# Kernel tuning notes

Measured on AMD Instinct MI355X. Metric: run time of the kernel, lower is better.

Reference implementation:

```python
"""Hybrid bidirectional encoder trunk: two interleaved layers.

Layer i uses token mixer (i mod 2): 0 -> multi-head latent attention (MLA, low-rank
compressed q / kv with a decoupled shared rotary key), 1 -> grouped-query attention
(GQA) with per-head QK RMSNorm and 2-D axial rotary positions. In every layer the
active token mixer runs in parallel with a 4-head cross-attention head group into
256 memory tokens; both groups read ONE combined input projection and are merged by
concatenation into ONE output projection. Each layer then applies a dense SwiGLU FFN.
All attention is bidirectional (no masks).

Inputs:  x (BATCH, SEQ, D_MODEL) float32, mem (BATCH, 256, D_MODEL) float32, weights.
Output:  (BATCH, SEQ, D_MODEL)
"""
import jax, jax.numpy as jnp
from jax import lax

D_MODEL = 1024
BATCH = 8
SEQ = 8192
DEPTH = 2

GRID_W = 64
ROPE_THETA = 10000.0
Q_BLOCK = 128
EPS = 1e-6
N_MIXERS = 2

N_MEM = 256
MEM_HEADS = 4
MEM_HEAD_DIM = 128
MEM_W = MEM_HEADS * MEM_HEAD_DIM

MLA_HEADS = 8
MLA_Q_RANK = 384
MLA_KV_RANK = 256
MLA_NOPE = 128
MLA_ROPE = 64
MLA_V = 128
MLA_IN_W = MLA_Q_RANK + MLA_KV_RANK + MLA_ROPE

GQA_HEADS = 8
GQA_KV_HEADS = 2
GQA_HEAD_DIM = 128
GQA_Q_W = GQA_HEADS * GQA_HEAD_DIM
GQA_KV_W = GQA_KV_HEADS * GQA_HEAD_DIM
GQA_IN_W = GQA_Q_W + 2 * GQA_KV_W

MIX_W = MLA_HEADS * MLA_V + MEM_W

D_FF = -(-8 * D_MODEL // (3 * 256)) * 256


def _rmsnorm(x, g):
    x32 = x.astype(jnp.float32)
    y = x32 * lax.rsqrt(jnp.mean(x32 * x32, axis=-1, keepdims=True) + EPS)
    return (y * g.astype(jnp.float32)).astype(x.dtype)


def _axial_rope_tables(seq, dim, dtype):
    """cos/sin for 2-D axial rotary: first dim/2 dims -> row, last dim/2 -> column."""
    rows = seq // GRID_W
    row = jnp.repeat(jnp.arange(rows, dtype=jnp.float32), GRID_W)
    col = jnp.tile(jnp.arange(GRID_W, dtype=jnp.float32), rows)
    axis_dim = dim // 2
    inv = ROPE_THETA ** (-jnp.arange(0, axis_dim, 2, dtype=jnp.float32) / axis_dim)
    ang_r = row[:, None] * inv
    ang_c = col[:, None] * inv
    tabs = (jnp.cos(ang_r), jnp.sin(ang_r), jnp.cos(ang_c), jnp.sin(ang_c))
    return tuple(t[:, None, :].astype(dtype) for t in tabs)


def _rope_1d(x, cos, sin):
    x1, x2 = jnp.split(x, 2, axis=-1)
    return jnp.concatenate([x1 * cos - x2 * sin, x2 * cos + x1 * sin], axis=-1)


def _apply_axial_rope(x, tabs):
    cos_r, sin_r, cos_c, sin_c = tabs
    xr, xc = jnp.split(x, 2, axis=-1)
    return jnp.concatenate([_rope_1d(xr, cos_r, sin_r), _rope_1d(xc, cos_c, sin_c)], axis=-1)


def _blocked_attention(q_parts, k_parts, v, scale):
    """Bidirectional softmax attention swept over 128-query blocks.

    q_parts: list of (B,S,H,d_i); k_parts: list of (B,S,Hk,d_i) or (B,S,d_i) (shared over heads);
    v: (B,S,Hk,Dv); H = Hk * G, query head h uses kv head h // G. Returns (B,S,H,Dv).
    """
    B, S, Hk, Dv = v.shape
    H = q_parts[0].shape[2]
    G = H // Hk
    nb = S // Q_BLOCK
    qb = tuple(q.reshape(B, nb, Q_BLOCK, Hk, G, q.shape[-1]).transpose(1, 0, 2, 3, 4, 5)
               for q in q_parts)

    def one_block(qs):
        s = None
        for qp, kp in zip(qs, k_parts):
            eq = 'bqkgd,bskd->bkgqs' if kp.ndim == 4 else 'bqkgd,bsd->bkgqs'
            t = jnp.einsum(eq, qp, kp, preferred_element_type=jnp.float32)
            s = t if s is None else s + t
        p = jax.nn.softmax(s * scale, axis=-1).astype(v.dtype)
        return jnp.einsum('bkgqs,bskd->bqkgd', p, v)

    out = lax.map(one_block, qb)
    return out.transpose(1, 0, 2, 3, 4, 5).reshape(B, S, H, Dv)


def _mla_mixer(p, q_a_norm, w_q_b, kv_a_norm, w_kv_b, q_norm, k_norm, rope):
    B, S, _ = p.shape
    c_q = p[..., :MLA_Q_RANK]
    c_kv = p[..., MLA_Q_RANK:MLA_Q_RANK + MLA_KV_RANK]
    k_pe = p[..., MLA_Q_RANK + MLA_KV_RANK:]
    q = (_rmsnorm(c_q, q_a_norm) @ w_q_b).reshape(B, S, MLA_HEADS, MLA_NOPE + MLA_ROPE)
    kv = (_rmsnorm(c_kv, kv_a_norm) @ w_kv_b).reshape(B, S, MLA_HEADS, MLA_NOPE + MLA_V)
    q_nope = _rmsnorm(q[..., :MLA_NOPE], q_norm[:MLA_NOPE])
    q_pe = _apply_axial_rope(_rmsnorm(q[..., MLA_NOPE:], q_norm[MLA_NOPE:]), rope)
    k_nope = _rmsnorm(kv[..., :MLA_NOPE], k_norm[:MLA_NOPE])
    v = kv[..., MLA_NOPE:]
    k_pe = _apply_axial_rope(_rmsnorm(k_pe, k_norm[MLA_NOPE:])[:, :, None, :], rope)[:, :, 0, :]
    out = _blocked_attention([q_nope, q_pe], [k_nope, k_pe], v,
                             (MLA_NOPE + MLA_ROPE) ** -0.5)
    return out.reshape(B, S, MLA_HEADS * MLA_V)


def _gqa_mixer(p, q_norm, k_norm, rope):
    B, S, _ = p.shape
    q = p[..., :GQA_Q_W].reshape(B, S, GQA_HEADS, GQA_HEAD_DIM)
    k = p[..., GQA_Q_W:GQA_Q_W + GQA_KV_W].reshape(B, S, GQA_KV_HEADS, GQA_HEAD_DIM)
    v = p[..., GQA_Q_W + GQA_KV_W:].reshape(B, S, GQA_KV_HEADS, GQA_HEAD_DIM)
    q = _apply_axial_rope(_rmsnorm(q, q_norm), rope)
    k = _apply_axial_rope(_rmsnorm(k, k_norm), rope)
    out = _blocked_attention([q], [k], v, GQA_HEAD_DIM ** -0.5)
    return out.reshape(B, S, GQA_Q_W)


def _memory_attention(q, mem_n, w_kv, q_norm, k_norm):
    B, S, _ = q.shape
    M = mem_n.shape[1]
    q = _rmsnorm(q.reshape(B, S, MEM_HEADS, MEM_HEAD_DIM), q_norm)
    kv = (mem_n @ w_kv).reshape(B, M, 2, MEM_HEADS, MEM_HEAD_DIM)
    k = _rmsnorm(kv[:, :, 0], k_norm)
    v = kv[:, :, 1]
    s = jnp.einsum('bqhd,bmhd->bhqm', q, k, preferred_element_type=jnp.float32)
    p = jax.nn.softmax(s * (MEM_HEAD_DIM ** -0.5), axis=-1).astype(v.dtype)
    return jnp.einsum('bhqm,bmhd->bqhd', p, v).reshape(B, S, MEM_W)


def _swiglu(h, w_gate_up, w_down):
    gu = h @ w_gate_up
    g, u = gu[..., :D_FF], gu[..., D_FF:]
    return (jax.nn.silu(g) * u) @ w_down


def setup_inputs(seed: int = 0) -> dict:
    key = jax.random.key(seed)
    ks = iter(jax.random.split(key, 32))
    n_mla = (DEPTH + 1) // 2
    n_gqa = DEPTH // 2

    def w(shape, fan_in):
        return jax.random.normal(next(ks), shape, jnp.float32) * (fan_in ** -0.5)

    def gain(shape):
        return 1.0 + 0.05 * jax.random.normal(next(ks), shape, jnp.float32)

    return {
        "x": jax.random.normal(next(ks), (BATCH, SEQ, D_MODEL), jnp.float32),
        "mem": jax.random.normal(next(ks), (BATCH, N_MEM, D_MODEL), jnp.float32),
        "mem_norm": gain((D_MODEL,)),
        "norm_mix": gain((DEPTH, D_MODEL)),
        "norm_ffn": gain((DEPTH, D_MODEL)),
        "w_out": w((DEPTH, MIX_W, D_MODEL), MIX_W),
        "w_mem_kv": w((DEPTH, D_MODEL, 2 * MEM_W), D_MODEL),
        "memq_norm": gain((DEPTH, MEM_HEAD_DIM)),
        "memk_norm": gain((DEPTH, MEM_HEAD_DIM)),
        "w_gate_up": w((DEPTH, D_MODEL, 2 * D_FF), D_MODEL),
        "w_down": w((DEPTH, D_FF, D_MODEL), D_FF),
        "mla_w_in": w((n_mla, D_MODEL, MLA_IN_W + MEM_W), D_MODEL),
        "mla_q_a_norm": gain((n_mla, MLA_Q_RANK)),
        "mla_w_q_b": w((n_mla, MLA_Q_RANK, MLA_HEADS * (MLA_NOPE + MLA_ROPE)), MLA_Q_RANK),
        "mla_kv_a_norm": gain((n_mla, MLA_KV_RANK)),
        "mla_w_kv_b": w((n_mla, MLA_KV_RANK, MLA_HEADS * (MLA_NOPE + MLA_V)), MLA_KV_RANK),
        "mla_q_norm": gain((n_mla, MLA_NOPE + MLA_ROPE)),
        "mla_k_norm": gain((n_mla, MLA_NOPE + MLA_ROPE)),
        "gqa_w_in": w((n_gqa, D_MODEL, GQA_IN_W + MEM_W), D_MODEL),
        "gqa_q_norm": gain((n_gqa, GQA_HEAD_DIM)),
        "gqa_k_norm": gain((n_gqa, GQA_HEAD_DIM)),
    }


def reference(x, mem, mem_norm, norm_mix, norm_ffn, w_out, w_mem_kv, memq_norm, memk_norm,
              w_gate_up, w_down, mla_w_in, mla_q_a_norm, mla_w_q_b, mla_kv_a_norm, mla_w_kv_b,
              mla_q_norm, mla_k_norm, gqa_w_in, gqa_q_norm, gqa_k_norm):
    S = x.shape[1]
    rope_mla = _axial_rope_tables(S, MLA_ROPE, x.dtype)
    rope_gqa = _axial_rope_tables(S, GQA_HEAD_DIM, x.dtype)
    mem_n = _rmsnorm(mem, mem_norm)
    for i in range(DEPTH):
        j = i // N_MIXERS
        h = _rmsnorm(x, norm_mix[i])
        if i % N_MIXERS == 0:
            proj = h @ mla_w_in[j]
            mix = _mla_mixer(proj[..., :MLA_IN_W], mla_q_a_norm[j], mla_w_q_b[j],
                             mla_kv_a_norm[j], mla_w_kv_b[j], mla_q_norm[j], mla_k_norm[j],
                             rope_mla)
            q_mem = proj[..., MLA_IN_W:]
        else:
            proj = h @ gqa_w_in[j]
            mix = _gqa_mixer(proj[..., :GQA_IN_W], gqa_q_norm[j], gqa_k_norm[j], rope_gqa)
            q_mem = proj[..., GQA_IN_W:]
        mem_out = _memory_attention(q_mem, mem_n, w_mem_kv[i], memq_norm[i], memk_norm[i])
        x = x + jnp.concatenate([mix, mem_out], axis=-1) @ w_out[i]
        x = x + _swiglu(_rmsnorm(x, norm_ffn[i]), w_gate_up[i], w_down[i])
    return x
```

## Files before the change

### kernel.hip

```cpp
#include <hip/hip_runtime.h>
#include <hip/hip_cooperative_groups.h>
#include <cstdio>
#include <cstdint>
namespace cg = cooperative_groups;

#ifndef MK_ONE_LAUNCH
#define MK_ONE_LAUNCH 1
#endif

typedef unsigned short bf16_t;
typedef short bf16x8 __attribute__((ext_vector_type(8)));
typedef short s16x4 __attribute__((ext_vector_type(4)));
typedef float f32x4 __attribute__((ext_vector_type(4)));
typedef float f32x16 __attribute__((ext_vector_type(16)));
typedef unsigned u32x4 __attribute__((ext_vector_type(4)));
typedef unsigned u32x2 __attribute__((ext_vector_type(2)));
#define LAS __attribute__((address_space(3)))

constexpr int NTOK = 65536, SEQ = 8192, DM = 1024, DFF = 2816, NMEMROWS = 2048;
constexpr float EPS = 1e-6f;
constexpr float LOG2_THETA = 13.287712379549449f;
constexpr float INV2PI = 0.15915494309189535f;
constexpr size_t MiB = 1ull << 20;
constexpr size_t WS_WT_IN0 = 0;
// ... 235 lines not shown
  for (int r = 0; r < 16; ++r) ps += p1[r];
  { auto rr = __builtin_amdgcn_permlane32_swap(__float_as_uint(ps), __float_as_uint(ps), false, false);
    ps = __uint_as_float(rr[0]) + __uint_as_float(rr[1]); }
  l_reg = l_reg * alpha + ps;
#define PK4(P, BASE, OUT) do { unsigned a0 = cvtpk(P[BASE + 0], P[BASE + 1]), a1 = cvtpk(P[BASE + 2], P[BASE + 3]);   \
    unsigned b0 = cvtpk(P[BASE + 4], P[BASE + 5]), b1 = cvtpk(P[BASE + 6], P[BASE + 7]);                              \
    auto r0 = __builtin_amdgcn_permlane32_swap(a0, b0, false, false); auto r1 = __builtin_amdgcn_permlane32_swap(a1, b1, false, false); \
    u32x4 w = {r0[0], r1[0], r0[1], r1[1]}; OUT = *reinterpret_cast<bf16x8*>(&w); } while (0)
  PK4(p0, 0, pa0); PK4(p0, 8, pa1); PK4(p1, 0, pa2); PK4(p1, 8, pa3);
#undef PK4
}
template <int DQK>
__device__ __forceinline__ void qkt(f32x16& p0, f32x16& p1, const char* Ks, const char* K2s, const bf16x8* qr, const char* q2l, int r32, int hi) {
#pragma unroll
  for (int r = 0; r < 16; ++r) { p0[r] = 0.f; p1[r] = 0.f; }
#pragma unroll
  for (int d0 = 0; d0 < 8; ++d0) { int cb = (d0 * 16 + hi * 8) * 2;
    bf16x8 b0 = *reinterpret_cast<const bf16x8*>(Ks + KSWZ(r32, cb));
    bf16x8 b1 = *reinterpret_cast<const bf16x8*>(Ks + KSWZ(32 + r32, cb));
    p0 = __builtin_amdgcn_mfma_f32_32x32x16_bf16(b0, qr[d0], p0, 0, 0, 0);
    p1 = __builtin_amdgcn_mfma_f32_32x32x16_bf16(b1, qr[d0], p1, 0, 0, 0); }
  if constexpr (DQK == 192) {
#pragma unroll
    for (int d0 = 0; d0 < 4; ++d0) { int cb = (d0 * 16 + hi * 8) * 2;
      bf16x8 b0 = *reinterpret_cast<const bf16x8*>(K2s + K2SWZ(r32, cb));
      bf16x8 b1 = *reinterpret_cast<const bf16x8*>(K2s + K2SWZ(32 + r32, cb));
      const bf16x8 q2 = *reinterpret_cast<const bf16x8*>(q2l + d0 * 1024);
      p0 = __builtin_amdgcn_mfma_f32_32x32x16_bf16(b0, q2, p0, 0, 0, 0);
      p1 = __builtin_amdgcn_mfma_f32_32x32x16_bf16(b1, q2, p1, 0, 0, 0); }
  }
}
__device__ __forceinline__ int v_st(int k, int c) { const int kk = (k & ~0xC) | ((k & 4) << 1) | ((k & 8) >> 1); return ((kk >> 3) * 4 + (c >> 5)) * 512 + ((kk & 7) * 32 + (c & 31)) * 2; }
__device__ __forceinline__ int v_rd_base(int lane) { return ((lane & 3) << 3) | (((lane >> 2) & 3) << 6) | (((lane >> 4) & 1) << 5) | (((lane >> 5) & 1) << 8); }
constexpr int v_rd_off(int d0, int ks, int half) { return d0 * 512 + ks * 4096 + half * 2048; }
template <int OFF> __device__ __forceinline__ s16x4 tr_read(int vb) {
  s16x4 r; asm volatile("ds_read_b64_tr_b16 %0, %1 offset:%2" : "=&v"(r) : "v"(vb), "i"(OFF) : "memory"); return r;
}
template <int D0> __device__ __forceinline__ void pv_one(f32x16& od, int vb, bf16x8 pa0, bf16x8 pa1, bf16x8 pa2, bf16x8 pa3) {
  const s16x4 l0 = tr_read<v_rd_off(D0, 0, 0)>(vb), h0 = tr_read<v_rd_off(D0, 0, 1)>(vb), l1 = tr_read<v_rd_off(D0, 1, 0)>(vb), h1 = tr_read<v_rd_off(D0, 1, 1)>(vb);
  const s16x4 l2 = tr_read<v_rd_off(D0, 2, 0)>(vb), h2 = tr_read<v_rd_off(D0, 2, 1)>(vb), l3 = tr_read<v_rd_off(D0, 3, 0)>(vb), h3 = tr_read<v_rd_off(D0, 3, 1)>(vb);
  asm volatile("s_waitcnt lgkmcnt(0)" ::: "memory"); SBAR();
#define PK(L, H) (bf16x8){L[0], L[1], L[2], L[3], H[0], H[1], H[2], H[3]}
  od = __builtin_amdgcn_mfma_f32_32x32x16_bf16(pa0, PK(l0, h0), od, 0, 0, 0);
  od = __builtin_amdgcn_mfma_f32_32x32x16_bf16(pa1, PK(l1, h1), od, 0, 0, 0);
  od = __builtin_amdgcn_mfma_f32_32x32x16_bf16(pa2, PK(l2, h2), od, 0, 0, 0);
  od = __builtin_amdgcn_mfma_f32_32x32x16_bf16(pa3, PK(l3, h3), od, 0, 0, 0);
#undef PK
}
__device__ __forceinline__ void pv_d0(f32x16* o, int vb, bf16x8 pa0, bf16x8 pa1, bf16x8 pa2, bf16x8 pa3) {
  pv_one<0>(o[0], vb, pa0, pa1, pa2, pa3); pv_one<1>(o[1], vb, pa0, pa1, pa2, pa3); pv_one<2>(o[2], vb, pa0, pa1, pa2, pa3); pv_one<3>(o[3], vb, pa0, pa1, pa2, pa3);
}

template <int DQK, int SDEPTH>
__device__ __forceinline__ void attn_body(const bf16_t* __restrict__ Qb, int ldq, const bf16_t* __restrict__ Kh, int ldk, const bf16_t* __restrict__ K2h, int ldk2,
                                          const bf16_t* __restrict__ Vh, int ldv, bf16_t* __restrict__ Ob, int ldo, int seq, float scale, char* lds) {
  constexpr int ND = 8;
  const int tid = opaque_tid(), wid = tid >> 6, lane = tid & 63, r32 = lane & 31, hi = lane >> 5;
  const float C = scale * 1.4426950408889634f, thr_s = THR / scale;
  char* V_lds = lds; char* K_lds = lds + OFF_K; char* K2_lds = lds + OFF_K2;
  float* ws = (float*)(lds + OFF_WS) + wid * 64; float* li_l = ws; float* al_l = ws + 32;
  float m_reg = -1e30f, l_reg = 0; f32x16 o[4]; bf16x8 qr[ND];
#pragma unroll
  for (int d = 0; d < 4; ++d)
#pragma unroll
    for (int r = 0; r < 16; ++r) o[d][r] = 0.f;
  const bf16_t* Qw = Qb + (long)(wid * QBLK + r32) * ldq + hi * 8;
#pragma unroll
  for (int d0 = 0; d0 < ND; ++d0) qr[d0] = *reinterpret_cast<const bf16x8*>(Qw + d0 * 16);
  char* q2l = lds + OFF_Q2 + (wid * 4 * 64 + lane) * 16;
  __syncthreads();
  if constexpr (DQK == 192) {
#pragma unroll
    for (int d0 = 0; d0 < 4; ++d0) *reinterpret_cast<bf16x8*>(q2l + d0 * 1024) = *reinterpret_cast<const bf16x8*>(Qw + (8 + d0) * 16);
  }
  const int sr = tid >> 4, sc = (tid & 15) * 8, vst0 = v_st(sr, sc), vst1 = v_st(32 + sr, sc);
  const int sr2 = tid >> 3, sc2 = (tid & 7) * 8;
  const unsigned voffV = (unsigned)(sr * ldv + sc) * 2u, voffK = (unsigned)(sr * ldk + sc) * 2u, voffK2 = (unsigned)(sr2 * ldk2 + sc2) * 2u;
  const size_t tsV = (size_t)ldv * 2, tsK = (size_t)ldk * 2, tsK2 = (size_t)ldk2 * 2;
  const int vb0 = (int)(uintptr_t)V_lds + v_rd_base(lane);
  struct { bf16x8 vs0, vs1, ks0, ks1, k2; } sr_[SDEPTH];
#define SLOAD(i, k0) do { const char* vb_ = (const char*)Vh + (size_t)(k0) * tsV; const char* kb_ = (const char*)Kh + (size_t)(k0) * tsK; \
    sr_[i].vs0 = *(const bf16x8*)(vb_ + voffV); sr_[i].vs1 = *(const bf16x8*)(vb_ + 32 * tsV + voffV); \
    sr_[i].ks0 = *(const bf16x8*)(kb_ + voffK); sr_[i].ks1 = *(const bf16x8*)(kb_ + 32 * tsK + voffK); \
    if constexpr (DQK == 192) sr_[i].k2 = *(const bf16x8*)((const char*)K2h + (size_t)(k0) * tsK2 + voffK2); } while (0)
#define SWRITE(b, i) do { *(bf16x8*)(V_lds + (b) * SHM_V + vst0) = sr_[i].vs0;          \
    *(bf16x8*)(V_lds + (b) * SHM_V + vst1) = sr_[i].vs1; int kc = sc * 2;               \
    *(bf16x8*)(K_lds + (b) * SHM_K + KSWZ(sr, kc)) = sr_[i].ks0;                       \
    *(bf16x8*)(K_lds + (b) * SHM_K + KSWZ(32 + sr, kc)) = sr_[i].ks1;                  \
    if constexpr (DQK == 192) *(bf16x8*)(K2_lds + (b) * SHM_K2 + K2SWZ(sr2, sc2 * 2)) = sr_[i].k2; } while (0)
#define SWAIT() do { if constexpr (SDEPTH == 1) asm volatile("s_waitcnt vmcnt(0)" ::: "memory"); else if constexpr (DQK == 192) asm volatile("s_waitcnt vmcnt(5)" ::: "memory"); else asm volatile("s_waitcnt vmcnt(4)" ::: "memory"); } while (0)
#define RESC(a) do { if (__any((a) < 1.f)) { if (hi == 0) al_l[r32] = (a); asm volatile("s_waitcnt lgkmcnt(0)" ::: "memory"); \
    _Pragma("unroll") for (int d = 0; d < 4; ++d) _Pragma("unroll") for (int r = 0; r < 16; ++r) o[d][r] *= al_l[crow(r, hi)]; } } while (0)
  f32x16 pA0, pA1, pB0, pB1; float mnA, mnB, alA, alB; bf16x8 pa0, pa1, pa2, pa3; const int NT = seq / KVBLK;
  constexpr int SE = 0, SO = SDEPTH - 1;
  SLOAD(SE, 0); asm volatile("s_waitcnt vmcnt(0)" ::: "memory"); SWRITE(0, SE); __syncthreads();
  qkt<DQK>(pA0, pA1, K_lds, K2_lds, qr, q2l, r32, hi); partialSM(pA0, pA1, m_reg, mnA, alA, C, thr_s);
  SLOAD(SO, KVBLK); if constexpr (SDEPTH == 2) { if (2 < NT) SLOAD(SE, 2 * KVBLK); }
  SWAIT(); SWRITE(1, SO); __syncthreads();
  for (int j = 1; j + 1 < NT; j += 2) {
    SBAR(); qkt<DQK>(pB0, pB1, K_lds + SHM_K, K2_lds + SHM_K2, qr, q2l, r32, hi);
    finishSM(pA0, pA1, alA, l_reg, pa0, pa1, pa2, pa3); SBAR();
    SLOAD(SO, (j + SDEPTH) * KVBLK); SBAR();
    pv_d0(o, vb0, pa0, pa1, pa2, pa3); partialSM(pB0, pB1, m_reg, mnB, alB, C, thr_s);
    __syncthreads(); SWAIT(); SWRITE(0, SE);
    RESC(alB); __syncthreads();
    SBAR(); qkt<DQK>(pA0, pA1, K_lds, K2_lds, qr, q2l, r32, hi);
    finishSM(pB0, pB1, alB, l_reg, pa0, pa1, pa2, pa3); SBAR();
    if (SDEPTH == 1 || j + 3 < NT) SLOAD(SE, (j + 1 + SDEPTH) * KVBLK); SBAR();
    pv_d0(o, vb0 + SHM_V, pa0, pa1, pa2, pa3); partialSM(pA0, pA1, m_reg, mnA, alA, C, thr_s);
    __syncthreads(); SWAIT(); SWRITE(1, SO);
    RESC(alA); __syncthreads();
  }
  SBAR(); qkt<DQK>(pB0, pB1, K_lds + SHM_K, K2_lds + SHM_K2, qr, q2l, r32, hi);
  finishSM(pA0, pA1, alA, l_reg, pa0, pa1, pa2, pa3); SBAR();
  pv_d0(o, vb0, pa0, pa1, pa2, pa3); partialSM(pB0, pB1, m_reg, mnB, alB, C, thr_s);
  __syncthreads(); RESC(alB);
  finishSM(pB0, pB1, alB, l_reg, pa0, pa1, pa2, pa3); SBAR();
  pv_d0(o, vb0 + SHM_V, pa0, pa1, pa2, pa3);
  if (hi == 0) li_l[r32] = l_reg; asm volatile("s_waitcnt lgkmcnt(0)" ::: "memory");
  float rli[16];
#pragma unroll
  for (int r = 0; r < 16; ++r) rli[r] = __builtin_amdgcn_rcpf(li_l[crow(r, hi)]);
  bf16_t* Ow = Ob + (long)(wid * QBLK) * ldo;
#pragma unroll
  for (int r = 0; r < 16; ++r) { int orow = crow(r, hi);
#pragma unroll
    for (int d0 = 0; d0 < 4; ++d0) Ow[(long)orow * ldo + d0 * 32 + r32] = f2bf(o[d0][r] * rli[r]); }
#undef SLOAD
#undef SWRITE
#undef SWAIT
#undef RESC
}
struct AttnJob { const bf16_t* Q; int ldq, qhs; const bf16_t* K; int ldk, khs; long kbs; const bf16_t* K2; int ldk2; const bf16_t* V; int ldv; bf16_t* O; int H, gshift, seq, nunits; float scale; };
template <int DQK, int SDEPTH>
__device__ __forceinline__ void run_attn(const AttnJob& a, char* lds) {
  for (int u = blockIdx.x; u < a.nunits; u += gridDim.x) {
    const int per_b = a.H * 32, b = u / per_b, rest = u - b * per_b, h = rest % a.H, qb = rest / a.H, kh = h >> a.gshift;
    const long tok0 = (long)b * SEQ + qb * 256;
    attn_body<DQK, SDEPTH>(a.Q + tok0 * a.ldq + h * a.qhs, a.ldq, a.K + (long)b * a.kbs + kh * a.khs, a.ldk, a.K2 + (long)b * SEQ * a.ldk2, a.ldk2,
                           a.V + (long)b * a.kbs + kh * a.khs, a.ldv, a.O + tok0 * 1536 + h * 128, 1536, a.seq, a.scale, lds);
  }
}
}

__device__ __forceinline__ void rms_rows(const float* __restrict__ src, const float* __restrict__ gain, bf16_t* __restrict__ dst, int nrows) {
  const int tid_ = opaque_tid(), wid = tid_ >> 6, lane = tid_ & 63;
  for (int row = blockIdx.x * 8 + wid; row < nrows; row += gridDim.x * 8) {
    const f32x4* s = (const f32x4*)(src + (size_t)row * DM);
    f32x4 v[4]; float ss = 0.f;
#pragma unroll
    for (int j = 0; j < 4; ++j) { v[j] = s[lane + 64 * j]; ss += v[j][0] * v[j][0] + v[j][1] * v[j][1] + v[j][2] * v[j][2] + v[j][3] * v[j][3]; }
    ss = wave_sum(ss);
    const float rs = rsqrtf(ss * (1.f / DM) + EPS);
#pragma unroll
    for (int j = 0; j < 4; ++j) { const f32x4 g = ((const f32x4*)gain)[lane + 64 * j];
      u32x2 w; w.x = cvtpk(v[j][0] * rs * g[0], v[j][1] * rs * g[1]); w.y = cvtpk(v[j][2] * rs * g[2], v[j][3] * rs * g[3]);
      *(u32x2*)(dst + (size_t)row * DM + (lane + 64 * j) * 4) = w; }
  }
}
template <int MODE>
__device__ __forceinline__ void prep_w(const float* __restrict__ src, int K, int Nsrc, bf16_t* __restrict__ dst, int Ndst) {
  const long total = (long)Ndst * (K / 8);
  for (long i = (long)blockIdx.x * 512 + opaque_tid(); i < total; i += (long)gridDim.x * 512) {
    const int n = (int)(i % Ndst), k8 = (int)(i / Ndst);
    int ns = n;
    if (MODE == 1) { const int pn = n >> 8, r = n & 255, bj = r >> 7, ii = r & 127; ns = bj * DFF + pn * 128 + ii; }
    float x[8];
#pragma unroll
    for (int j = 0; j < 8; ++j) x[j] = (ns < Nsrc) ? src[(size_t)(k8 * 8 + j) * Nsrc + ns] : 0.f;
    u32x4 w; w.x = cvtpk(x[0], x[1]); w.y = cvtpk(x[2], x[3]); w.z = cvtpk(x[4], x[5]); w.w = cvtpk(x[6], x[7]);
    *(u32x4*)(dst + (size_t)n * K + k8 * 8) = w;
  }
}
template <int NE> __device__ __forceinline__ void ld_seg(float* v, const bf16_t* p, int lane) {
#pragma unroll
  for (int j = 0; j < NE; ++j) v[j] = bf2f(p[lane + 64 * j]);
}
template <int NE> __device__ __forceinline__ void st_seg(const float* v, bf16_t* p, int lane) {
#pragma unroll
  for (int j = 0; j < NE; ++j) p[lane + 64 * j] = f2bf(v[j]);
}
template <int NE, int ROPE> __device__ __forceinline__ void norm_seg(float* v, const float* __restrict__ gain, int lane, int prow, int pcol) {
  float ss = 0.f;
#pragma unroll
  for (int j = 0; j < NE; ++j) ss += v[j] * v[j];
  ss = wave_sum(ss);
  const float rs = rsqrtf(ss * (1.f / (64 * NE)) + EPS);
#pragma unroll
  for (int j = 0; j < NE; ++j) v[j] = v[j] * rs * gain[lane + 64 * j];
  if constexpr (ROPE && NE == 2) {
    const int f = lane & 31; const float inv = exp2f(-(float)(2 * f) * (1.f / 64.f) * LOG2_THETA);
#pragma unroll
    for (int j = 0; j < 2; ++j) {
      const float partner = __shfl_xor(v[j], 32, 64);
      const float ang = (float)(j == 0 ? prow : pcol) * inv;
      float rev = ang * INV2PI; rev -= floorf(rev);
      const float c = __builtin_amdgcn_cosf(rev), s = __builtin_amdgcn_sinf(rev);
      v[j] = (lane < 32) ? v[j] * c - partner * s : v[j] * c + partner * s;
    }
  }
  if constexpr (ROPE && NE == 1) {
    const int f = lane & 15; const float inv = exp2f(-(float)(2 * f) * (1.f / 32.f) * LOG2_THETA);
    const float partner = __shfl_xor(v[0], 16, 64);
    const float ang = (float)(lane < 32 ? prow : pcol) * inv;
    float rev = ang * INV2PI; rev -= floorf(rev);
    const float c = __builtin_amdgcn_cosf(rev), s = __builtin_amdgcn_sinf(rev);
    v[0] = (lane & 16) ? v[0] * c + partner * s : v[0] * c - partner * s;
  }
}

constexpr int LDS_BYTES = pg8::STAGE_BYTES;
static_assert(att::SHM_ATTN <= LDS_BYTES, "lds");
constexpr int NPHASE = 18;
#ifndef PHMASK
#define PHMASK 0xf
#endif
#ifndef A128_SD
#define A128_SD 1
#endif
#ifndef KARG
#define KARG 0
#endif
#define wt_in0 ((bf16_t*)(p.ws + WS_WT_IN0))
#define wt_qb ((bf16_t*)(p.ws + WS_WT_QB))
#define wt_kvb ((bf16_t*)(p.ws + WS_WT_KVB))
#define wt_out ((bf16_t*)(p.ws + WS_WT_OUT))
#define wt_memkv ((bf16_t*)(p.ws + WS_WT_MEMKV))
#define wt_gu ((bf16_t*)(p.ws + WS_WT_GU))
#define wt_dn ((bf16_t*)(p.ws + WS_WT_DN))
#define wt_in1 ((bf16_t*)(p.ws + WS_WT_IN1))
#define memn ((bf16_t*)(p.ws + WS_MEMN))
#define memkv ((bf16_t*)(p.ws + WS_MEMKV))
#define hbuf ((bf16_t*)(p.ws + WS_HM))
#define mix ((bf16_t*)(p.ws + WS_HM))
#define proj ((bf16_t*)(p.ws + WS_R))
#define act ((bf16_t*)(p.ws + WS_R))
#define qbuf ((bf16_t*)(p.ws + WS_Q))
#define kvbuf ((bf16_t*)(p.ws + WS_KV))

struct GemmJob { const bf16_t* A; int lda; const bf16_t* Bt; int M, N, K; int kind; bf16_t* O; int ldc; const float* res; int coff; };

__device__ __forceinline__ int gemm_jobs(const Params& p, int ph, int gi, GemmJob& j) {
  const float* x = p.in[0];
  j.M = NTOK; j.res = nullptr; j.coff = 0; j.O = nullptr; j.ldc = 0;
  switch (ph) {
  case 1:
    if (gi == 0) { j.A = hbuf; j.lda = 1024; j.Bt = wt_in0; j.N = 1280; j.K = 1024; j.kind = 0; j.O = proj; j.ldc = 1280; }
    else { j.A = memn; j.lda = 1024; j.Bt = wt_memkv + (size_t)(gi - 1) * 1024 * 1024; j.M = NMEMROWS; j.N = 1024; j.K = 1024; j.kind = 0; j.O = memkv + (size_t)(gi - 1) * NMEMROWS * 1024; j.ldc = 1024; j.coff = (gi - 1) * 128; }
    return 3;
  case 3:
    if (gi == 0) { j.A = proj; j.lda = 1280; j.Bt = wt_qb; j.N = 1536; j.K = 384; j.kind = 0; j.O = qbuf; j.ldc = 1536; }
    else { j.A = proj + 384; j.lda = 1280; j.Bt = wt_kvb; j.N = 2048; j.K = 256; j.kind = 0; j.O = kvbuf; j.ldc = 2048; }
    return 2;
  case 6: case 14: { const int L = ph == 6 ? 0 : 1;
    j.A = mix; j.lda = 1536; j.Bt = wt_out + (size_t)L * 1024 * 1536; j.N = 1024; j.K = 1536; j.kind = 1; j.res = L == 0 ? x : p.out; return 1; }
  case 8: case 16: { const int L = ph == 8 ? 0 : 1;
    j.A = hbuf; j.lda = 1024; j.Bt = wt_gu + (size_t)L * 5632 * 1024; j.N = 5632; j.K = 1024; j.kind = 2; j.O = act; return 1; }
  case 9: case 17: { const int L = ph == 9 ? 0 : 1;
    j.A = act; j.lda = DFF; j.Bt = wt_dn + (size_t)L * 1024 * 2816; j.N = 1024; j.K = DFF; j.kind = 1; j.res = p.out; return 1; }
  case 11:
    j.A = hbuf; j.lda = 1024; j.Bt = wt_in1; j.N = 2048; j.K = 1024; j.kind = 0; j.O = proj; j.ldc = 2048; return 1;
  default: return 0;
  }
}

__global__ __launch_bounds__(512) void mega(Params p_) {
  extern __shared__ __attribute__((aligned(16))) unsigned char shm[];
  LAS unsigned char* glds = (LAS unsigned char*)shm;
  char* alds = (char*)shm;
  const Params* pp = (const Params*)__builtin_amdgcn_kernarg_segment_ptr();
  const int ph_lo = p_.ph_lo, ph_hi = p_.ph_hi;

  for (int ph = ph_lo; ph < ph_hi; ++ph) {
#if KARG
    asm volatile("" : "+s"(pp));
    const Params& p = *pp;
#else
    const Params& p = p_;
#endif
    const float* x = p.in[0];
    const int tid_ = opaque_tid(), wid = tid_ >> 6, lane = tid_ & 63;
    const int gw = blockIdx.x * 8 + wid, nw = gridDim.x * 8;
    if (PHMASK & 1) switch (ph) {
    case 0: {
      prep_w<0>(p.in[11], 1024, 1216, wt_in0, 1280);
      prep_w<0>(p.in[13], 384, 1536, wt_qb, 1536);
      prep_w<0>(p.in[15], 256, 2048, wt_kvb, 2048);
      for (int i = 0; i < 2; ++i) {
        prep_w<0>(p.in[5] + (size_t)i * 1536 * 1024, 1536, 1024, wt_out + (size_t)i * 1024 * 1536, 1024);
        prep_w<0>(p.in[6] + (size_t)i * 1024 * 1024, 1024, 1024, wt_memkv + (size_t)i * 1024 * 1024, 1024);
        prep_w<1>(p.in[9] + (size_t)i * 1024 * 5632, 1024, 5632, wt_gu + (size_t)i * 5632 * 1024, 5632);
        prep_w<0>(p.in[10] + (size_t)i * 2816 * 1024, 2816, 1024, wt_dn + (size_t)i * 1024 * 2816, 1024);
      }
      prep_w<0>(p.in[18], 1024, 2048, wt_in1, 2048);
      rms_rows(p.in[1], p.in[2], memn, NMEMROWS);
      rms_rows(x, p.in[3], hbuf, NTOK);
    } break;
    case 2: {
      for (int t = gw; t < NTOK; t += nw) {
        const int s = t & (SEQ - 1), prow = s >> 6, pcol = s & 63;
        bf16_t* row = proj + (size_t)t * 1280;
        float cq[6], ckv[4], kpe[1], qm[4][2];
        ld_seg<6>(cq, row, lane); ld_seg<4>(ckv, row + 384, lane); ld_seg<1>(kpe, row + 640, lane);
#pragma unroll
        for (int h = 0; h < 4; ++h) ld_seg<2>(qm[h], row + 704 + h * 128, lane);
        norm_seg<6, 0>(cq, p.in[12], lane, 0, 0); norm_seg<4, 0>(ckv, p.in[14], lane, 0, 0); norm_seg<1, 1>(kpe, p.in[17] + 128, lane, prow, pcol);
#pragma unroll
        for (int h = 0; h < 4; ++h) norm_seg<2, 0>(qm[h], p.in[7], lane, 0, 0);
        st_seg<6>(cq, row, lane); st_seg<4>(ckv, row + 384, lane); st_seg<1>(kpe, row + 640, lane);
#pragma unroll
        for (int h = 0; h < 4; ++h) st_seg<2>(qm[h], row + 704 + h * 128, lane);
      }
      for (int r = gw; r < 2 * NMEMROWS; r += nw) {
        const int i = r / NMEMROWS;
        bf16_t* row = memkv + (size_t)r * 1024;
        float k[4][2];
#pragma unroll
        for (int h = 0; h < 4; ++h) ld_seg<2>(k[h], row + h * 128, lane);
#pragma unroll
        for (int h = 0; h < 4; ++h) norm_seg<2, 0>(k[h], p.in[8] + i * 128, lane, 0, 0);
#pragma unroll
        for (int h = 0; h < 4; ++h) st_seg<2>(k[h], row + h * 128, lane);
      }
    } break;
    case 4: {
      for (int t = gw; t < NTOK; t += nw) {
        const int s = t & (SEQ - 1), prow = s >> 6, pcol = s & 63;
        bf16_t* qrow = qbuf + (size_t)t * 1536; bf16_t* kvrow = kvbuf + (size_t)t * 2048;
        float qn[8][2], qp[8][1], kn[8][2];
#pragma unroll
        for (int h = 0; h < 8; ++h) { ld_seg<2>(qn[h], qrow + h * 192, lane); ld_seg<1>(qp[h], qrow + h * 192 + 128, lane); ld_seg<2>(kn[h], kvrow + h * 256, lane); }
#pragma unroll
        for (int h = 0; h < 8; ++h) { norm_seg<2, 0>(qn[h], p.in[16], lane, 0, 0); norm_seg<1, 1>(qp[h], p.in[16] + 128, lane, prow, pcol); norm_seg<2, 0>(kn[h], p.in[17], lane, 0, 0); }
#pragma unroll
        for (int h = 0; h < 8; ++h) { st_seg<2>(qn[h], qrow + h * 192, lane); st_seg<1>(qp[h], qrow + h * 192 + 128, lane); st_seg<2>(kn[h], kvrow + h * 256, lane); }
      }
    } break;
    case 7: case 15: rms_rows(p.out, p.in[4] + (ph == 7 ? 0 : 1024), hbuf, NTOK); break;
    case 10: rms_rows(p.out, p.in[3] + 1024, hbuf, NTOK); break;
    case 12: {
      for (int t = gw; t < NTOK; t += nw) {
        const int s = t & (SEQ - 1), prow = s >> 6, pcol = s & 63;
        bf16_t* row = proj + (size_t)t * 2048;
        float q[8][2], k[2][2], qm[4][2];
#pragma unroll
        for (int h = 0; h < 8; ++h) ld_seg<2>(q[h], row + h * 128, lane);
#pragma unroll
        for (int h = 0; h < 2; ++h) ld_seg<2>(k[h], row + 1024 + h * 128, lane);
#pragma unroll
        for (int h = 0; h < 4; ++h) ld_seg<2>(qm[h], row + 1536 + h * 128, lane);
#pragma unroll
        for (int h = 0; h < 8; ++h) norm_seg<2, 1>(q[h], p.in[19], lane, prow, pcol);
#pragma unroll
        for (int h = 0; h < 2; ++h) norm_seg<2, 1>(k[h], p.in[20], lane, prow, pcol);
#pragma unroll
        for (int h = 0; h < 4; ++h) norm_seg<2, 0>(qm[h], p.in[7] + 128, lane, 0, 0);
#pragma unroll
        for (int h = 0; h < 8; ++h) st_seg<2>(q[h], row + h * 128, lane);
#pragma unroll
        for (int h = 0; h < 2; ++h) st_seg<2>(k[h], row + 1024 + h * 128, lane);
#pragma unroll
        for (int h = 0; h < 4; ++h) st_seg<2>(qm[h], row + 1536 + h * 128, lane);
      }
    } break;
    default: break;
    }
    if (PHMASK & 2) {
      GemmJob j; const int ng = gemm_jobs(p, ph, 0, j);
      for (int gi = 0; gi < ng; ++gi) {
        if (gi) gemm_jobs(p, ph, gi, j);
        if (j.kind == 0) pg8::run_gemm(glds, j.A, j.lda, j.Bt, j.M, j.N, j.K, pg8::EpiBf16{j.O, j.ldc}, j.coff);
        else if (j.kind == 1) pg8::run_gemm(glds, j.A, j.lda, j.Bt, j.M, j.N, j.K, pg8::EpiResF32{p.out, j.res}, j.coff);
        else pg8::run_gemm(glds, j.A, j.lda, j.Bt, j.M, j.N, j.K, pg8::EpiSwiGLU{j.O}, j.coff);
      }
    }
    if ((PHMASK & 12) && (ph == 5 || ph == 13)) {
      const int L = ph == 5 ? 0 : 1;
      att::AttnJob a;
      if (L == 0) {
        a.Q = qbuf; a.ldq = 1536; a.qhs = 192; a.K = kvbuf; a.ldk = 2048; a.khs = 256; a.kbs = (long)SEQ * 2048; a.K2 = proj + 640; a.ldk2 = 1280;
        a.V = kvbuf + 128; a.ldv = 2048; a.O = mix; a.H = 8; a.gshift = 0; a.seq = SEQ; a.nunits = 2048; a.scale = 0.072168783648703220f;
        if (PHMASK & 4) att::run_attn<192, 1>(a, alds);
      } else {
        a.Q = proj; a.ldq = 2048; a.qhs = 128; a.K = proj + 1024; a.ldk = 2048; a.khs = 128; a.kbs = (long)SEQ * 2048; a.K2 = proj; a.ldk2 = 0;
        a.V = proj + 1280; a.ldv = 2048; a.O = mix; a.H = 8; a.gshift = 2; a.seq = SEQ; a.nunits = 2048; a.scale = 0.088388347648318440f;
      }
      for (int pass = (L == 0 ? 1 : 0); pass < 2; ++pass) {
        if (pass == 1) {
          a.Q = L == 0 ? proj + 704 : proj + 1536; a.ldq = L == 0 ? 1280 : 2048; a.qhs = 128;
          a.K = memkv + (size_t)L * NMEMROWS * 1024; a.ldk = 1024; a.khs = 128; a.kbs = 256 * 1024; a.K2 = a.K; a.ldk2 = 0;
          a.V = a.K + 512; a.ldv = 1024; a.O = mix + 1024; a.H = 4; a.gshift = 0; a.seq = 256; a.nunits = 1024; a.scale = 0.088388347648318440f;
        }
        if (PHMASK & 8) att::run_attn<128, A128_SD>(a, alds);
      }
    }
    if (ph + 1 < ph_hi) cg::this_grid().sync();
  }
}

extern "C" void kernel_launch(void* const* d_in, const int* in_sizes, int n_in, void* d_out, int out_size, void* d_ws, size_t ws_size, hipStream_t stream) {
  static int grid = 0;
  if (grid == 0) {
    if (n_in != 21 || in_sizes[0] != NTOK * DM || out_size != NTOK * DM || ws_size < WS_END) {
      fprintf(stderr, "kernel_launch: shape/workspace mismatch (n_in %d, in0 %d, out %d, ws %zu, need %zu)\n", n_in, n_in > 0 ? in_sizes[0] : -1, out_size, ws_size, (size_t)WS_END);
      grid = -1; return; }
    int dev = 0, cus = 0, per_cu = 0;
    (void)hipGetDevice(&dev); (void)hipDeviceGetAttribute(&cus, hipDeviceAttributeMultiprocessorCount, dev);
    if (hipFuncSetAttribute((const void*)mega, hipFuncAttributeMaxDynamicSharedMemorySize, LDS_BYTES) != hipSuccess) { fprintf(stderr, "kernel_launch: hipFuncSetAttribute failed\n"); grid = -1; return; }
    if (hipOccupancyMaxActiveBlocksPerMultiprocessor(&per_cu, (const void*)mega, 512, LDS_BYTES) != hipSuccess || per_cu < 1) { fprintf(stderr, "kernel_launch: occupancy query says %d\n", per_cu); per_cu = 1; }
    (void)hipGetLastError();
    grid = cus * 1;
    if (grid <= 0) grid = 256;
  }
  if (grid < 0) return;
  Params p{};
  for (int i = 0; i < 21; ++i) p.in[i] = (const float*)d_in[i];
  p.out = (float*)d_out; p.ws = (unsigned char*)d_ws;
#if MK_ONE_LAUNCH
  p.ph_lo = 0; p.ph_hi = NPHASE;
  void* args[] = {&p};
  hipError_t e = hipLaunchCooperativeKernel((const void*)mega, dim3(grid), dim3(512), args, LDS_BYTES, stream);
  if (e != hipSuccess) fprintf(stderr, "kernel_launch: cooperative launch failed: %s (grid %d)\n", hipGetErrorString(e), grid);
#else
  for (int ph = 0; ph < NPHASE; ++ph) {
    p.ph_lo = ph; p.ph_hi = ph + 1;
    hipLaunchKernelGGL(mega, dim3(grid), dim3(512), LDS_BYTES, stream, p);
  }
#endif
}
```

Before: 10.36 ms.

## Fuse MLA latent norms into q/kv post-processing phase and fold gains into weights

Removes the separate phase-2 normalization pass by folding the q_a and kv_a RMSNorm gains into the q_b and kv_b weights during weight prep. The per-row RMS scales are then applied in phase 4, which now reads both proj and the q/kv buffers. The input-projection and q_b weight columns are permuted so that nope and rope parts sit contiguously, and the attention job gets a separate Q2 pointer for the rope part. The norm/rope passes are rewritten with 8-element-per-lane vector loads and shuffle reductions. This saves one grid-wide sync and one full pass over proj, at the cost of a more complex phase 4 and reliance on the linearity of applying the norm scale after the matmul.

```diff
diff --git a/kernel.hip b/kernel.hip
--- a/kernel.hip
+++ b/kernel.hip
@@ -311,7 +311,7 @@
 }
 
 template <int DQK, int SDEPTH>
-__device__ __forceinline__ void attn_body(const bf16_t* __restrict__ Qb, int ldq, const bf16_t* __restrict__ Kh, int ldk, const bf16_t* __restrict__ K2h, int ldk2,
+__device__ __forceinline__ void attn_body(const bf16_t* __restrict__ Qb, const bf16_t* __restrict__ Q2b, int ldq, const bf16_t* __restrict__ Kh, int ldk, const bf16_t* __restrict__ K2h, int ldk2,
                                           const bf16_t* __restrict__ Vh, int ldv, bf16_t* __restrict__ Ob, int ldo, int seq, float scale, char* lds) {
   constexpr int ND = 8;
   const int tid = opaque_tid(), wid = tid >> 6, lane = tid & 63, r32 = lane & 31, hi = lane >> 5;
@@ -330,7 +330,7 @@
   __syncthreads();
   if constexpr (DQK == 192) {
 #pragma unroll
-    for (int d0 = 0; d0 < 4; ++d0) *reinterpret_cast<bf16x8*>(q2l + d0 * 1024) = *reinterpret_cast<const bf16x8*>(Qw + (8 + d0) * 16);
+    for (int d0 = 0; d0 < 4; ++d0) *reinterpret_cast<bf16x8*>(q2l + d0 * 1024) = *reinterpret_cast<const bf16x8*>(Q2b + (long)(wid * QBLK + r32) * ldq + hi * 8 + d0 * 16);
   }
   const int sr = tid >> 4, sc = (tid & 15) * 8, vst0 = v_st(sr, sc), vst1 = v_st(32 + sr, sc);
   const int sr2 = tid >> 3, sc2 = (tid & 7) * 8;
@@ -390,13 +390,13 @@
 #undef SWAIT
 #undef RESC
 }
-struct AttnJob { const bf16_t* Q; int ldq, qhs; const bf16_t* K; int ldk, khs; long kbs; const bf16_t* K2; int ldk2; const bf16_t* V; int ldv; bf16_t* O; int H, gshift, seq, nunits; float scale; };
+struct AttnJob { const bf16_t* Q; const bf16_t* Q2; int ldq, qhs; const bf16_t* K; int ldk, khs; long kbs; const bf16_t* K2; int ldk2; const bf16_t* V; int ldv; bf16_t* O; int H, gshift, seq, nunits; float scale; };
 template <int DQK, int SDEPTH>
 __device__ __forceinline__ void run_attn(const AttnJob& a, char* lds) {
   for (int u = blockIdx.x; u < a.nunits; u += gridDim.x) {
     const int per_b = a.H * 32, b = u / per_b, rest = u - b * per_b, h = rest % a.H, qb = rest / a.H, kh = h >> a.gshift;
     const long tok0 = (long)b * SEQ + qb * 256;
-    attn_body<DQK, SDEPTH>(a.Q + tok0 * a.ldq + h * a.qhs, a.ldq, a.K + (long)b * a.kbs + kh * a.khs, a.ldk, a.K2 + (long)b * SEQ * a.ldk2, a.ldk2,
+    attn_body<DQK, SDEPTH>(a.Q + tok0 * a.ldq + h * a.qhs, a.Q2 + tok0 * a.ldq + h * 64, a.ldq, a.K + (long)b * a.kbs + kh * a.khs, a.ldk, a.K2 + (long)b * SEQ * a.ldk2, a.ldk2,
                            a.V + (long)b * a.kbs + kh * a.khs, a.ldv, a.O + tok0 * 1536 + h * 128, 1536, a.seq, a.scale, lds);
   }
 }
@@ -418,17 +418,53 @@
   }
 }
 template <int MODE>
-__device__ __forceinline__ void prep_w(const float* __restrict__ src, int K, int Nsrc, bf16_t* __restrict__ dst, int Ndst) {
+__device__ __forceinline__ void prep_w(const float* __restrict__ src, int K, int Nsrc, bf16_t* __restrict__ dst, int Ndst, const float* __restrict__ kgain) {
   const long total = (long)Ndst * (K / 8);
   for (long i = (long)blockIdx.x * 512 + opaque_tid(); i < total; i += (long)gridDim.x * 512) {
     const int n = (int)(i % Ndst), k8 = (int)(i / Ndst);
     int ns = n;
     if (MODE == 1) { const int pn = n >> 8, r = n & 255, bj = r >> 7, ii = r & 127; ns = bj * DFF + pn * 128 + ii; }
+    if (MODE == 2) { ns = n < 640 ? n : (n < 1152 ? n + 64 : (n < 1216 ? n - 512 : Nsrc)); }
+    if (MODE == 3) { ns = n < 1024 ? (n >> 7) * 192 + (n & 127) : ((n - 1024) >> 6) * 192 + 128 + ((n - 1024) & 63); }
     float x[8];
 #pragma unroll
     for (int j = 0; j < 8; ++j) x[j] = (ns < Nsrc) ? src[(size_t)(k8 * 8 + j) * Nsrc + ns] : 0.f;
+    if (kgain) {
+#pragma unroll
+      for (int j = 0; j < 8; ++j) x[j] *= kgain[k8 * 8 + j];
+    }
     u32x4 w; w.x = cvtpk(x[0], x[1]); w.y = cvtpk(x[2], x[3]); w.z = cvtpk(x[4], x[5]); w.w = cvtpk(x[6], x[7]);
     *(u32x4*)(dst + (size_t)n * K + k8 * 8) = w;
+  }
+}
+__device__ __forceinline__ void unpack8(u32x4 w, float* v) {
+#pragma unroll
+  for (int i = 0; i < 4; ++i) { v[2 * i] = __uint_as_float(w[i] << 16); v[2 * i + 1] = __uint_as_float(w[i] & 0xffff0000u); }
+}
+__device__ __forceinline__ u32x4 pack8(const float* v) { u32x4 w; w.x = cvtpk(v[0], v[1]); w.y = cvtpk(v[2], v[3]); w.z = cvtpk(v[4], v[5]); w.w = cvtpk(v[6], v[7]); return w; }
+__device__ __forceinline__ float sumsq8(const float* v) { float s = 0.f;
+#pragma unroll
+  for (int j = 0; j < 8; ++j) s += v[j] * v[j];
+  return s; }
+template <int GL> __device__ __forceinline__ float group_sum(float s) {
+#pragma unroll
+  for (int o = 1; o < GL; o <<= 1) s += __shfl_xor(s, o, 64);
+  return s;
+}
+__device__ __forceinline__ void load8(float* g, const float* __restrict__ p) { const f32x4 a = *(const f32x4*)p, b = *(const f32x4*)(p + 4);
+  g[0] = a[0]; g[1] = a[1]; g[2] = a[2]; g[3] = a[3]; g[4] = b[0]; g[5] = b[1]; g[6] = b[2]; g[7] = b[3]; }
+template <int GL> __device__ __forceinline__ void norm8(float* v, const float* g) {
+  const float ss = group_sum<GL>(sumsq8(v)); const float rs = rsqrtf(ss * (1.f / (GL * 8)) + EPS);
+#pragma unroll
+  for (int j = 0; j < 8; ++j) v[j] *= rs * g[j];
+}
+template <int XM> __device__ __forceinline__ void rope8(float* v, const float* inv, float pos, bool first) {
+#pragma unroll
+  for (int j = 0; j < 8; ++j) {
+    const float partner = __shfl_xor(v[j], XM, 64);
+    float rev = pos * inv[j] * INV2PI; rev -= floorf(rev);
+    const float c = __builtin_amdgcn_cosf(rev), s = __builtin_amdgcn_sinf(rev);
+    v[j] = first ? v[j] * c - partner * s : v[j] * c + partner * s;
   }
 }
 template <int NE> __device__ __forceinline__ void ld_seg(float* v, const bf16_t* p, int lane) {
@@ -473,6 +509,9 @@
 constexpr int NPHASE = 18;
 #ifndef PHMASK
 #define PHMASK 0xf
+#endif
+#ifndef REPMASK
+#define REPMASK 0
 #endif
 #ifndef A128_SD
 #define A128_SD 1
@@ -531,6 +570,7 @@
   const int ph_lo = p_.ph_lo, ph_hi = p_.ph_hi;
 
   for (int ph = ph_lo; ph < ph_hi; ++ph) {
+    if (ph == 2) continue;
 #if KARG
     asm volatile("" : "+s"(pp));
     const Params& p = *pp;
@@ -538,88 +578,95 @@
     const Params& p = p_;
 #endif
     const float* x = p.in[0];
+    for (int rep = 0; rep < 1 + ((REPMASK >> ph) & 1); ++rep) {
     const int tid_ = opaque_tid(), wid = tid_ >> 6, lane = tid_ & 63;
     const int gw = blockIdx.x * 8 + wid, nw = gridDim.x * 8;
     if (PHMASK & 1) switch (ph) {
     case 0: {
-      prep_w<0>(p.in[11], 1024, 1216, wt_in0, 1280);
-      prep_w<0>(p.in[13], 384, 1536, wt_qb, 1536);
-      prep_w<0>(p.in[15], 256, 2048, wt_kvb, 2048);
+      prep_w<2>(p.in[11], 1024, 1216, wt_in0, 1280, nullptr);
+      prep_w<3>(p.in[13], 384, 1536, wt_qb, 1536, p.in[12]);
+      prep_w<0>(p.in[15], 256, 2048, wt_kvb, 2048, p.in[14]);
       for (int i = 0; i < 2; ++i) {
-        prep_w<0>(p.in[5] + (size_t)i * 1536 * 1024, 1536, 1024, wt_out + (size_t)i * 1024 * 1536, 1024);
-        prep_w<0>(p.in[6] + (size_t)i * 1024 * 1024, 1024, 1024, wt_memkv + (size_t)i * 1024 * 1024, 1024);
-        prep_w<1>(p.in[9] + (size_t)i * 1024 * 5632, 1024, 5632, wt_gu + (size_t)i * 5632 * 1024, 5632);
-        prep_w<0>(p.in[10] + (size_t)i * 2816 * 1024, 2816, 1024, wt_dn + (size_t)i * 1024 * 2816, 1024);
+        prep_w<0>(p.in[5] + (size_t)i * 1536 * 1024, 1536, 1024, wt_out + (size_t)i * 1024 * 1536, 1024, nullptr);
+        prep_w<0>(p.in[6] + (size_t)i * 1024 * 1024, 1024, 1024, wt_memkv + (size_t)i * 1024 * 1024, 1024, nullptr);
+        prep_w<1>(p.in[9] + (size_t)i * 1024 * 5632, 1024, 5632, wt_gu + (size_t)i * 5632 * 1024, 5632, nullptr);
+        prep_w<0>(p.in[10] + (size_t)i * 2816 * 1024, 2816, 1024, wt_dn + (size_t)i * 1024 * 2816, 1024, nullptr);
       }
-      prep_w<0>(p.in[18], 1024, 2048, wt_in1, 2048);
+      prep_w<0>(p.in[18], 1024, 2048, wt_in1, 2048, nullptr);
       rms_rows(p.in[1], p.in[2], memn, NMEMROWS);
       rms_rows(x, p.in[3], hbuf, NTOK);
     } break;
-    case 2: {
+    case 4: {
+      const int l16 = lane & 15, l8 = lane & 7;
+      float inv64[8], g_mq[8], g_qn[8], g_qp[8], g_kn[8], g_kp[8];
+#pragma unroll
+      for (int j = 0; j < 8; ++j) inv64[j] = exp2f(-(float)(2 * ((l8 & 1) * 8 + j)) * (1.f / 32.f) * LOG2_THETA);
+      load8(g_mq, p.in[7] + l16 * 8); load8(g_qn, p.in[16] + l16 * 8); load8(g_qp, p.in[16] + 128 + l8 * 8); load8(g_kn, p.in[17] + l16 * 8); load8(g_kp, p.in[17] + 128 + l8 * 8);
+      const bool first64 = !(l8 & 2);
       for (int t = gw; t < NTOK; t += nw) {
-        const int s = t & (SEQ - 1), prow = s >> 6, pcol = s & 63;
-        bf16_t* row = proj + (size_t)t * 1280;
-        float cq[6], ckv[4], kpe[1], qm[4][2];
-        ld_seg<6>(cq, row, lane); ld_seg<4>(ckv, row + 384, lane); ld_seg<1>(kpe, row + 640, lane);
-#pragma unroll
-        for (int h = 0; h < 4; ++h) ld_seg<2>(qm[h], row + 704 + h * 128, lane);
-        norm_seg<6, 0>(cq, p.in[12], lane, 0, 0); norm_seg<4, 0>(ckv, p.in[14], lane, 0, 0); norm_seg<1, 1>(kpe, p.in[17] + 128, lane, prow, pcol);
-#pragma unroll
-        for (int h = 0; h < 4; ++h) norm_seg<2, 0>(qm[h], p.in[7], lane, 0, 0);
-        st_seg<6>(cq, row, lane); st_seg<4>(ckv, row + 384, lane); st_seg<1>(kpe, row + 640, lane);
-#pragma unroll
-        for (int h = 0; h < 4; ++h) st_seg<2>(qm[h], row + 704 + h * 128, lane);
+        const int sq = t & (SEQ - 1); const float pos64 = (float)((l8 < 4) ? (sq >> 6) : (sq & 63));
+        bf16_t* pr = proj + (size_t)t * 1280 + lane * 8; bf16_t* qrow = qbuf + (size_t)t * 1536 + lane * 8; bf16_t* kvrow = kvbuf + (size_t)t * 2048 + lane * 8;
+        const u32x4 P0 = *(const u32x4*)pr, P1 = *(const u32x4*)(pr + 512);
+        u32x4 P2 = {0u, 0u, 0u, 0u}; if (lane < 32) P2 = *(const u32x4*)(pr + 1024);
+        const u32x4 Q0 = *(const u32x4*)qrow, Q1 = *(const u32x4*)(qrow + 512), Q2 = *(const u32x4*)(qrow + 1024);
+        const u32x4 KV0 = *(const u32x4*)kvrow, KV1 = *(const u32x4*)(kvrow + 512), KV2 = *(const u32x4*)(kvrow + 1024), KV3 = *(const u32x4*)(kvrow + 1536);
+        float a[8], b[8];
+        unpack8(P0, a); unpack8(P1, b);
+        const float s0 = sumsq8(a), s1 = sumsq8(b);
+        const float ssq = wave_sum(lane < 48 ? s0 : 0.f), sskv = wave_sum((lane >= 48 ? s0 : 0.f) + (lane < 16 ? s1 : 0.f));
+        const float rs_q = rsqrtf(ssq * (1.f / 384.f) + EPS), rs_kv = rsqrtf(sskv * (1.f / 256.f) + EPS);
+        norm8<16>(b, g_mq); if (lane >= 16) *(u32x4*)(pr + 512) = pack8(b);
+        unpack8(P2, a);
+        { const float s8 = group_sum<8>(sumsq8(a)), s16 = s8 + __shfl_xor(s8, 8, 64);
+          const float rsA = rsqrtf(s16 * (1.f / 128.f) + EPS), rsB = rsqrtf(s8 * (1.f / 64.f) + EPS);
+#pragma unroll
+          for (int j = 0; j < 8; ++j) { b[j] = a[j] * rsB * g_kp[j]; a[j] = a[j] * rsA * g_mq[j]; }
+          rope8<2>(b, inv64, pos64, first64);
+#pragma unroll
+          for (int j = 0; j < 8; ++j) a[j] = lane < 16 ? a[j] : b[j];
+          if (lane < 24) *(u32x4*)(pr + 1024) = pack8(a); }
+        unpack8(Q0, a);
+#pragma unroll
+        for (int j = 0; j < 8; ++j) a[j] *= rs_q;
+        norm8<16>(a, g_qn); *(u32x4*)qrow = pack8(a);
+        unpack8(Q1, a);
+#pragma unroll
+        for (int j = 0; j < 8; ++j) a[j] *= rs_q;
+        norm8<16>(a, g_qn); *(u32x4*)(qrow + 512) = pack8(a);
+        unpack8(Q2, a);
+#pragma unroll
+        for (int j = 0; j < 8; ++j) a[j] *= rs_q;
+        norm8<8>(a, g_qp); rope8<2>(a, inv64, pos64, first64); *(u32x4*)(qrow + 1024) = pack8(a);
+        const bool is_k = !((lane >> 4) & 1);
+#define KVCHUNK(W, OFF) do { unpack8(W, a); _Pragma("unroll") for (int j = 0; j < 8; ++j) { a[j] *= rs_kv; b[j] = a[j]; } norm8<16>(b, g_kn); \
+          _Pragma("unroll") for (int j = 0; j < 8; ++j) a[j] = is_k ? b[j] : a[j]; *(u32x4*)(kvrow + (OFF)) = pack8(a); } while (0)
+        KVCHUNK(KV0, 0); KVCHUNK(KV1, 512); KVCHUNK(KV2, 1024); KVCHUNK(KV3, 1536);
+#undef KVCHUNK
       }
       for (int r = gw; r < 2 * NMEMROWS; r += nw) {
-        const int i = r / NMEMROWS;
-        bf16_t* row = memkv + (size_t)r * 1024;
-        float k[4][2];
-#pragma unroll
-        for (int h = 0; h < 4; ++h) ld_seg<2>(k[h], row + h * 128, lane);
-#pragma unroll
-        for (int h = 0; h < 4; ++h) norm_seg<2, 0>(k[h], p.in[8] + i * 128, lane, 0, 0);
-#pragma unroll
-        for (int h = 0; h < 4; ++h) st_seg<2>(k[h], row + h * 128, lane);
-      }
-    } break;
-    case 4: {
-      for (int t = gw; t < NTOK; t += nw) {
-        const int s = t & (SEQ - 1), prow = s >> 6, pcol = s & 63;
-        bf16_t* qrow = qbuf + (size_t)t * 1536; bf16_t* kvrow = kvbuf + (size_t)t * 2048;
-        float qn[8][2], qp[8][1], kn[8][2];
-#pragma unroll
-        for (int h = 0; h < 8; ++h) { ld_seg<2>(qn[h], qrow + h * 192, lane); ld_seg<1>(qp[h], qrow + h * 192 + 128, lane); ld_seg<2>(kn[h], kvrow + h * 256, lane); }
-#pragma unroll
-        for (int h = 0; h < 8; ++h) { norm_seg<2, 0>(qn[h], p.in[16], lane, 0, 0); norm_seg<1, 1>(qp[h], p.in[16] + 128, lane, prow, pcol); norm_seg<2, 0>(kn[h], p.in[17], lane, 0, 0); }
-#pragma unroll
-        for (int h = 0; h < 8; ++h) { st_seg<2>(qn[h], qrow + h * 192, lane); st_seg<1>(qp[h], qrow + h * 192 + 128, lane); st_seg<2>(kn[h], kvrow + h * 256, lane); }
+        float g_mk[8]; load8(g_mk, p.in[8] + (r / NMEMROWS) * 128 + l16 * 8);
+        bf16_t* row = memkv + (size_t)r * 1024 + lane * 8;
+        float a[8]; unpack8(*(const u32x4*)row, a); norm8<16>(a, g_mk); *(u32x4*)row = pack8(a);
       }
     } break;
     case 7: case 15: rms_rows(p.out, p.in[4] + (ph == 7 ? 0 : 1024), hbuf, NTOK); break;
     case 10: rms_rows(p.out, p.in[3] + 1024, hbuf, NTOK); break;
     case 12: {
+      const int l16 = lane & 15;
+      float inv128[8], g_q[8], g_k[8], g_mq[8];
+#pragma unroll
+      for (int j = 0; j < 8; ++j) inv128[j] = exp2f(-(float)(2 * ((l16 & 3) * 8 + j)) * (1.f / 64.f) * LOG2_THETA);
+      load8(g_q, p.in[19] + l16 * 8); load8(g_k, p.in[20] + l16 * 8); load8(g_mq, p.in[7] + 128 + l16 * 8);
+      const bool first128 = !(l16 & 4);
       for (int t = gw; t < NTOK; t += nw) {
-        const int s = t & (SEQ - 1), prow = s >> 6, pcol = s & 63;
-        bf16_t* row = proj + (size_t)t * 2048;
-        float q[8][2], k[2][2], qm[4][2];
-#pragma unroll
-        for (int h = 0; h < 8; ++h) ld_seg<2>(q[h], row + h * 128, lane);
-#pragma unroll
-        for (int h = 0; h < 2; ++h) ld_seg<2>(k[h], row + 1024 + h * 128, lane);
-#pragma unroll
-        for (int h = 0; h < 4; ++h) ld_seg<2>(qm[h], row + 1536 + h * 128, lane);
-#pragma unroll
-        for (int h = 0; h < 8; ++h) norm_seg<2, 1>(q[h], p.in[19], lane, prow, pcol);
-#pragma unroll
-        for (int h = 0; h < 2; ++h) norm_seg<2, 1>(k[h], p.in[20], lane, prow, pcol);
-#pragma unroll
-        for (int h = 0; h < 4; ++h) norm_seg<2, 0>(qm[h], p.in[7] + 128, lane, 0, 0);
-#pragma unroll
-        for (int h = 0; h < 8; ++h) st_seg<2>(q[h], row + h * 128, lane);
-#pragma unroll
-        for (int h = 0; h < 2; ++h) st_seg<2>(k[h], row + 1024 + h * 128, lane);
-#pragma unroll
-        for (int h = 0; h < 4; ++h) st_seg<2>(qm[h], row + 1536 + h * 128, lane);
+        const int sq = t & (SEQ - 1); const float pos128 = (float)((l16 < 8) ? (sq >> 6) : (sq & 63));
+        bf16_t* row = proj + (size_t)t * 2048 + lane * 8;
+        const u32x4 W0 = *(const u32x4*)row, W1 = *(const u32x4*)(row + 512), W2 = *(const u32x4*)(row + 1024), W3 = *(const u32x4*)(row + 1536);
+        float a[8];
+        unpack8(W0, a); norm8<16>(a, g_q); rope8<4>(a, inv128, pos128, first128); *(u32x4*)row = pack8(a);
+        unpack8(W1, a); norm8<16>(a, g_q); rope8<4>(a, inv128, pos128, first128); *(u32x4*)(row + 512) = pack8(a);
+        unpack8(W2, a); norm8<16>(a, g_k); rope8<4>(a, inv128, pos128, first128); if (lane < 32) *(u32x4*)(row + 1024) = pack8(a);
+        unpack8(W3, a); norm8<16>(a, g_mq); *(u32x4*)(row + 1536) = pack8(a);
       }
     } break;
     default: break;
@@ -637,21 +684,22 @@
       const int L = ph == 5 ? 0 : 1;
       att::AttnJob a;
       if (L == 0) {
-        a.Q = qbuf; a.ldq = 1536; a.qhs = 192; a.K = kvbuf; a.ldk = 2048; a.khs = 256; a.kbs = (long)SEQ * 2048; a.K2 = proj + 640; a.ldk2 = 1280;
+        a.Q = qbuf; a.Q2 = qbuf + 1024; a.ldq = 1536; a.qhs = 128; a.K = kvbuf; a.ldk = 2048; a.khs = 256; a.kbs = (long)SEQ * 2048; a.K2 = proj + 1152; a.ldk2 = 1280;
         a.V = kvbuf + 128; a.ldv = 2048; a.O = mix; a.H = 8; a.gshift = 0; a.seq = SEQ; a.nunits = 2048; a.scale = 0.072168783648703220f;
         if (PHMASK & 4) att::run_attn<192, 1>(a, alds);
       } else {
-        a.Q = proj; a.ldq = 2048; a.qhs = 128; a.K = proj + 1024; a.ldk = 2048; a.khs = 128; a.kbs = (long)SEQ * 2048; a.K2 = proj; a.ldk2 = 0;
+        a.Q = proj; a.Q2 = proj; a.ldq = 2048; a.qhs = 128; a.K = proj + 1024; a.ldk = 2048; a.khs = 128; a.kbs = (long)SEQ * 2048; a.K2 = proj; a.ldk2 = 0;
         a.V = proj + 1280; a.ldv = 2048; a.O = mix; a.H = 8; a.gshift = 2; a.seq = SEQ; a.nunits = 2048; a.scale = 0.088388347648318440f;
       }
       for (int pass = (L == 0 ? 1 : 0); pass < 2; ++pass) {
         if (pass == 1) {
-          a.Q = L == 0 ? proj + 704 : proj + 1536; a.ldq = L == 0 ? 1280 : 2048; a.qhs = 128;
+          a.Q = L == 0 ? proj + 640 : proj + 1536; a.Q2 = a.Q; a.ldq = L == 0 ? 1280 : 2048; a.qhs = 128;
           a.K = memkv + (size_t)L * NMEMROWS * 1024; a.ldk = 1024; a.khs = 128; a.kbs = 256 * 1024; a.K2 = a.K; a.ldk2 = 0;
           a.V = a.K + 512; a.ldv = 1024; a.O = mix + 1024; a.H = 4; a.gshift = 0; a.seq = 256; a.nunits = 1024; a.scale = 0.088388347648318440f;
         }
         if (PHMASK & 8) att::run_attn<128, A128_SD>(a, alds);
       }
+    }
     }
     if (ph + 1 < ph_hi) cg::this_grid().sync();
   }
```

After: 10.26 ms. Within noise of the previous version (-1.0%).
